# Kernel tuning notes

Hardware: AMD Instinct MI355X
Metric: run time of the kernel (lower is better)

The kernel has to match this reference:

```python
"""Hybrid YOCO-style autoregressive decoder trunk (DEPTH layers).

Layers 0..DEPTH//2-1 (self-decoder, mixer A): stick-breaking causal self-attention heads in parallel
with 4 memory cross-attention heads, then a causal ConvFFN. After the last A layer one shared K/V is
projected from the normalised residual stream; every later layer (cross-decoder, mixer B) uses its own
queries with dilated sliding-window attention (three (window, dilation) head groups with ALiBi,
combined by softmax denominators) over that shared K/V, in parallel with 4 memory heads, then a causal
ConvFFN. Pre-RMSNorm everywhere, plain residual adds, final RMSNorm.

Inputs: x (BATCH, SEQ, D_MODEL) float32, mem (BATCH, MEM_LEN, D_MODEL) float32, parameters.
Output: (BATCH, SEQ, D_MODEL).
"""
import jax, jax.numpy as jnp
from jax import lax

D_MODEL = 1024
BATCH = 32
SEQ = 2048
DEPTH = 2

MEM_LEN = 256
HEAD_DIM = 64
N_SB_HEADS = 12
N_MEM_HEADS = 4
DIL_GROUPS = ((128, 1), (512, 4), (2048, 16))
HEADS_PER_GROUP = 4
N_DIL_HEADS = HEADS_PER_GROUP * len(DIL_GROUPS)
SB_WIDTH = N_SB_HEADS * HEAD_DIM
MEM_WIDTH = N_MEM_HEADS * HEAD_DIM
DIL_WIDTH = N_DIL_HEADS * HEAD_DIM
D_FF = 2816
CONV_WIDTH = 3
Q_BLOCK = 128
N_A_LAYERS = DEPTH // 2
N_B_LAYERS = DEPTH - N_A_LAYERS
EPS = 1e-6
ALIBI_MAX_BIAS = 8.0


def rmsnorm(x, g):
    xf = x.astype(jnp.float32)
    y = xf * lax.rsqrt(jnp.mean(xf * xf, axis=-1, keepdims=True) + EPS)
    return (y * g.astype(jnp.float32)).astype(x.dtype)


def alibi_slopes(n):
    return 2.0 ** (-ALIBI_MAX_BIAS * jnp.arange(1, n + 1, dtype=jnp.float32) / n)


def _heads(t, n_heads):
    return t.reshape(t.shape[0], t.shape[1], n_heads, HEAD_DIM)


def stick_breaking_attention(q, k, v):
    '''q, k, v: (B, S, H, Dh). A[t,s] = beta[t,s] * prod_{s<j<t} (1 - beta[t,j]), s < t only.'''
    s_len = q.shape[1]
    scale = HEAD_DIM ** -0.5
    outs = []
    for blk in range(s_len // Q_BLOCK):
        q0 = blk * Q_BLOCK
        k_end = q0 + Q_BLOCK
        z = jnp.einsum('bqhd,bkhd->bhqk', q[:, q0:k_end], k[:, :k_end]).astype(jnp.float32) * scale
        t_pos = q0 + jnp.arange(Q_BLOCK)[:, None]
        s_pos = jnp.arange(k_end)[None, :]
        causal = s_pos < t_pos
        log_stay = jnp.where(causal, -jax.nn.softplus(z), 0.0)
        later = lax.cumsum(log_stay, axis=3, reverse=True) - log_stay
        w = jnp.where(causal, jnp.exp(jax.nn.log_sigmoid(z) + later), 0.0)
        outs.append(jnp.einsum('bhqk,bkhd->bqhd', w.astype(v.dtype), v[:, :k_end]))
    return jnp.concatenate(outs, axis=1)


def dilated_window_attention(q, k, v, slopes, window, dilation):
    '''Causal dilated sliding window: query t reads t, t-d, t-2d, ..., t-window.
    Keys are gathered by stride (residue classes mod d), then a banded block softmax with ALiBi.
    Returns output (B, S, H, Dh) and log softmax denominator (B, S, H).'''
    b, s_len, n_h, dh = q.shape
    w_sub = window // dilation
    blk = w_sub
    L = s_len // dilation
    nb = -(-L // blk)
    Lp = nb * blk

    def by_residue(t):
        return t.reshape(b, L, dilation, n_h, dh).transpose(0, 2, 1, 3, 4)

    qs, ks, vs = by_residue(q), by_residue(k), by_residue(v)
    qb = jnp.pad(qs, ((0, 0), (0, 0), (0, Lp - L), (0, 0), (0, 0))).reshape(b, dilation, nb, blk, n_h, dh)

    def key_blocks(t):
        tp = jnp.pad(t, ((0, 0), (0, 0), (blk, Lp - L), (0, 0), (0, 0)))
        prev = tp[:, :, :Lp].reshape(b, dilation, nb, blk, n_h, dh)
        cur = tp[:, :, blk:].reshape(b, dilation, nb, blk, n_h, dh)
        return jnp.concatenate([prev, cur], axis=3)

    kb, vb = key_blocks(ks), key_blocks(vs)
    sc = jnp.einsum('brnqhd,brnkhd->brnhqk', qb, kb).astype(jnp.float32) * dh ** -0.5
    n_idx = jnp.arange(nb)[:, None, None]
    i_idx = jnp.arange(blk)[None, :, None]
    j_idx = jnp.arange(2 * blk)[None, None, :]
    delta = i_idx + blk - j_idx
    valid = (delta >= 0) & (delta <= w_sub) & (n_idx * blk - blk + j_idx >= 0)
    bias = -slopes[None, :, None, None] * (delta * dilation).astype(jnp.float32)[:, None]
    sc = jnp.where(valid[:, None], sc + bias, -jnp.inf)
    m = jnp.max(sc, axis=-1, keepdims=True)
    p = jnp.exp(sc - m)
    denom = jnp.sum(p, axis=-1)
    o = jnp.einsum('brnhqk,brnkhd->brnqhd', p.astype(v.dtype), vb).astype(jnp.float32)
    o = o / jnp.moveaxis(denom, 3, 4)[..., None]
    lse = jnp.moveaxis(m[..., 0] + jnp.log(denom), 3, 4)

    def back(t):
        t = t.reshape((b, dilation, Lp) + t.shape[4:])[:, :, :L]
        t = jnp.swapaxes(t, 1, 2)
        return t.reshape((b, s_len) + t.shape[3:])

    return back(o).astype(q.dtype), back(lse)


def memory_branch(q_mem, mem, norm_mem, w_mem_kv):
    '''q_mem (B, S, MEM_WIDTH); mem (B, MEM_LEN, D). Full softmax over the memory tokens.'''
    k_m, v_m = jnp.split(rmsnorm(mem, norm_mem) @ w_mem_kv, 2, axis=-1)
    q, k, v = _heads(q_mem, N_MEM_HEADS), _heads(k_m, N_MEM_HEADS), _heads(v_m, N_MEM_HEADS)
    sc = jnp.einsum('bqhd,bkhd->bhqk', q, k).astype(jnp.float32) * HEAD_DIM ** -0.5
    p = jax.nn.softmax(sc, axis=-1)
    o = jnp.einsum('bhqk,bkhd->bqhd', p.astype(v.dtype), v)
    return o.reshape(q_mem.shape)


def conv_ffn(x, w_up, w_conv, w_down):
    '''Gated MLP with causal depthwise conv (width 3) between up-projection and activation.'''
    s_len = x.shape[1]
    u = x @ w_up
    up = jnp.pad(u, ((0, 0), (CONV_WIDTH - 1, 0), (0, 0)))
    c = w_conv[0] * up[:, 0:s_len]
    for j in range(1, CONV_WIDTH):
        c = c + w_conv[j] * up[:, j:j + s_len]
    a, g = jnp.split(c, 2, axis=-1)
    return (jax.nn.silu(g) * a) @ w_down


def self_decoder_layer(x, mem, norm_attn, w_in, w_out, norm_mem, w_mem_kv, norm_ffn, ffn_up, ffn_conv, ffn_down):
    b, s_len, _ = x.shape
    proj = rmsnorm(x, norm_attn) @ w_in
    q_sb, k_sb, v_sb, q_mem = jnp.split(proj, [SB_WIDTH, 2 * SB_WIDTH, 3 * SB_WIDTH], axis=-1)
    o_sb = stick_breaking_attention(_heads(q_sb, N_SB_HEADS), _heads(k_sb, N_SB_HEADS), _heads(v_sb, N_SB_HEADS))
    o_mem = memory_branch(q_mem, mem, norm_mem, w_mem_kv)
    x = x + jnp.concatenate([o_sb.reshape(b, s_len, SB_WIDTH), o_mem], axis=-1) @ w_out
    return x + conv_ffn(rmsnorm(x, norm_ffn), ffn_up, ffn_conv, ffn_down)


def cross_decoder_layer(x, k_sh, v_sh, mem, norm_attn, w_in, w_out, norm_mem, w_mem_kv, norm_ffn, ffn_up, ffn_conv, ffn_down):
    b, s_len, _ = x.shape
    proj = rmsnorm(x, norm_attn) @ w_in
    q_dil, q_mem = jnp.split(proj, [DIL_WIDTH], axis=-1)
    q_dil = _heads(q_dil, N_DIL_HEADS)
    slopes = alibi_slopes(N_DIL_HEADS)
    outs, lses = [], []
    for g, (window, dilation) in enumerate(DIL_GROUPS):
        hs = slice(g * HEADS_PER_GROUP, (g + 1) * HEADS_PER_GROUP)
        o_g, lse_g = dilated_window_attention(q_dil[:, :, hs], k_sh[:, :, hs], v_sh[:, :, hs], slopes[hs], window, dilation)
        outs.append(o_g)
        lses.append(lse_g)
    alpha = jax.nn.softmax(jnp.stack(lses, axis=0), axis=0)
    o_dil = jnp.concatenate([o * alpha[g][..., None].astype(o.dtype) for g, o in enumerate(outs)], axis=2)
    o_mem = memory_branch(q_mem, mem, norm_mem, w_mem_kv)
    x = x + jnp.concatenate([o_dil.reshape(b, s_len, DIL_WIDTH), o_mem], axis=-1) @ w_out
    return x + conv_ffn(rmsnorm(x, norm_ffn), ffn_up, ffn_conv, ffn_down)


def setup_inputs(seed: int = 0) -> dict:
    key = jax.random.key(seed)
    ks = jax.random.split(key, 24)

    def w(k, shape, fan_in):
        return jax.random.normal(k, shape, jnp.float32) * fan_in ** -0.5

    def gain(k, shape):
        return 1.0 + 0.02 * jax.random.normal(k, shape, jnp.float32)

    na, nb = N_A_LAYERS, N_B_LAYERS
    return {
        'x': jax.random.normal(ks[0], (BATCH, SEQ, D_MODEL), jnp.float32),
        'mem': jax.random.normal(ks[1], (BATCH, MEM_LEN, D_MODEL), jnp.float32),
        'a_norm_attn': gain(ks[2], (na, D_MODEL)),
        'a_w_in': w(ks[3], (na, D_MODEL, 3 * SB_WIDTH + MEM_WIDTH), D_MODEL),
        'a_w_out': w(ks[4], (na, SB_WIDTH + MEM_WIDTH, D_MODEL), SB_WIDTH + MEM_WIDTH),
        'a_norm_mem': gain(ks[5], (na, D_MODEL)),
        'a_w_mem_kv': w(ks[6], (na, D_MODEL, 2 * MEM_WIDTH), D_MODEL),
        'a_norm_ffn': gain(ks[7], (na, D_MODEL)),
        'a_ffn_up': w(ks[8], (na, D_MODEL, 2 * D_FF), D_MODEL),
        'a_ffn_conv': w(ks[9], (na, CONV_WIDTH, 2 * D_FF), CONV_WIDTH),
        'a_ffn_down': w(ks[10], (na, D_FF, D_MODEL), D_FF),
        'kv_norm': gain(ks[11], (D_MODEL,)),
        'w_kv_shared': w(ks[12], (D_MODEL, 2 * DIL_WIDTH), D_MODEL),
        'b_norm_attn': gain(ks[13], (nb, D_MODEL)),
        'b_w_in': w(ks[14], (nb, D_MODEL, DIL_WIDTH + MEM_WIDTH), D_MODEL),
        'b_w_out': w(ks[15], (nb, DIL_WIDTH + MEM_WIDTH, D_MODEL), DIL_WIDTH + MEM_WIDTH),
        'b_norm_mem': gain(ks[16], (nb, D_MODEL)),
        'b_w_mem_kv': w(ks[17], (nb, D_MODEL, 2 * MEM_WIDTH), D_MODEL),
        'b_norm_ffn': gain(ks[18], (nb, D_MODEL)),
        'b_ffn_up': w(ks[19], (nb, D_MODEL, 2 * D_FF), D_MODEL),
        'b_ffn_conv': w(ks[20], (nb, CONV_WIDTH, 2 * D_FF), CONV_WIDTH),
        'b_ffn_down': w(ks[21], (nb, D_FF, D_MODEL), D_FF),
        'final_norm': gain(ks[22], (D_MODEL,)),
    }


def reference(x, mem, a_norm_attn, a_w_in, a_w_out, a_norm_mem, a_w_mem_kv, a_norm_ffn, a_ffn_up, a_ffn_conv, a_ffn_down,
              kv_norm, w_kv_shared, b_norm_attn, b_w_in, b_w_out, b_norm_mem, b_w_mem_kv, b_norm_ffn, b_ffn_up, b_ffn_conv,
              b_ffn_down, final_norm):
    b, s_len, _ = x.shape
    h = x
    k_sh = None
    v_sh = None
    for layer in range(DEPTH):
        if layer < N_A_LAYERS:
            i = layer
            h = self_decoder_layer(h, mem, a_norm_attn[i], a_w_in[i], a_w_out[i], a_norm_mem[i], a_w_mem_kv[i],
                                   a_norm_ffn[i], a_ffn_up[i], a_ffn_conv[i], a_ffn_down[i])
            if layer == N_A_LAYERS - 1:
                k_flat, v_flat = jnp.split(rmsnorm(h, kv_norm) @ w_kv_shared, 2, axis=-1)
                k_sh = _heads(k_flat, N_DIL_HEADS)
                v_sh = _heads(v_flat, N_DIL_HEADS)
        else:
            j = layer - N_A_LAYERS
            h = cross_decoder_layer(h, k_sh, v_sh, mem, b_norm_attn[j], b_w_in[j], b_w_out[j], b_norm_mem[j],
                                    b_w_mem_kv[j], b_norm_ffn[j], b_ffn_up[j], b_ffn_conv[j], b_ffn_down[j])
    return rmsnorm(h, final_norm)
```

## Files before the change

kernel.hip:

```cpp
#include <hip/hip_runtime.h>
#include <hip/hip_cooperative_groups.h>
#include <cstdio>
#include <cstdint>
namespace cg = cooperative_groups;
namespace pg8 {
#define PG8_LAS __attribute__((address_space(3)))
typedef unsigned short bf16_t;
typedef short bf16x8 __attribute__((ext_vector_type(8)));
typedef float f32x4 __attribute__((ext_vector_type(4)));
typedef unsigned u32x4 __attribute__((ext_vector_type(4)));
constexpr int BM = 256, BK = 64, HALF = 128, HTB = HALF * BK * 2  , STAGE_BYTES = 8 * HTB, NXCD = 8, WGM = 8;

__host__ __device__ __forceinline__ int lds_byte(int r, int c) { const int st = (r >> 4) * 2 + (c >> 5), rr = r & 15, cc = c & 31, ob = rr * 64 + cc * 2; return st * 1024 + (ob ^ (((ob >> 9) & 1) << 5)); }
__host__ __device__ __forceinline__ void stage_rc(int b, int& R, int& C) { const int st = b / 1024, sb = b % 1024, swz = sb ^ (((sb >> 9) & 1) << 5); R = (st >> 1) * 16 + swz / 64; C = (st & 1) * 32 + (swz % 64) / 2; }
__host__ __device__ __forceinline__ int perm32(int rho) { const int n = rho >> 4, i = rho & 15; return 8 * (i >> 2) + 4 * n + (i & 3); }

struct Unit { int pm, pn; };
struct Gemm { const bf16_t* A; const bf16_t* Bt; int M, N, K; };

struct StaticOrder {
    int nM, nN, nwg, G, c;
    __host__ __device__ void init(int M, int N, int G_, int c_) { nM = M / BM; nN = N / BM; nwg = nM * nN; G = G_; c = c_; }
    __host__ __device__ bool next(int i, Unit& u) const {
        const long L = (long)i * G + c; if (L >= nwg) return false;
// ... 66 lines not shown
                    if (hb) { u32x4 w; w.x = cvt_pk_bf16(v0[0], v0[1]); w.y = cvt_pk_bf16(v0[2], v0[3]); w.z = cvt_pk_bf16(v1[0], v1[1]); w.w = cvt_pk_bf16(v1[2], v1[3]); *(u32x4*)(hb + o2) = w; }
                    if (outf) { *(f32x4*)(outf + o2) = v0; *(f32x4*)(outf + o2 + 4) = v1; } }
                ss += __shfl_xor(ss, 16); ss += __shfl_xor(ss, 32);
                if (fq == 0) ssp[(size_t)row * 16 + u.pn * 4 + wc] = ss; }
        }
    }
};
struct EpiConvGate {
    static constexpr bool PERM = true, AFTER_DRAIN = false;
    bf16_t* act; const float* ssp; const float* cw; float* side; PG8_LAS f32x4* X;
    __device__ __forceinline__ void operator()(const f32x4 (&acc)[2][2][4][2], const Unit& u, int wr, int wc, int fr, int fq) const {
        const int lane = threadIdx.x & 63, wid = wr * 4 + wc;
        const int rowb = u.pm * BM + wr * 64 + fr;
        float rs[2][4]; rows_rstd8(rs, ssp, rowb, fq);
        const int cn0 = u.pn * BM + wc * 32 + 8 * fq;
        if (fr >= 14) {
#pragma unroll
            for (int ai = 0; ai < 2; ++ai)
#pragma unroll
                for (int bj = 0; bj < 2; ++bj)
#pragma unroll
                    for (int n = 0; n < 2; ++n) { const f32x4 v = acc[ai][bj][3][n] * rs[ai][3];
                        X[((((wid * 2 + ai) * 2 + (fr - 14)) * 2 + bj) * 2 + n) * 4 + fq] = v;
                        if (ai == 1 && wr == 1) *(f32x4*)(side + ((size_t)u.pm * 4 + 2 + (fr - 14)) * 5632 + cn0 + bj * HALF + 4 * n) = v; }
        }
        if (wr == 0 && fr < 2) {
#pragma unroll
            for (int bj = 0; bj < 2; ++bj)
#pragma unroll
                for (int n = 0; n < 2; ++n) *(f32x4*)(side + ((size_t)u.pm * 4 + fr) * 5632 + cn0 + bj * HALF + 4 * n) = acc[0][bj][0][n] * rs[0][0];
        }
        asm volatile("s_waitcnt lgkmcnt(0)" ::: "memory"); __builtin_amdgcn_s_barrier(); asm volatile("" ::: "memory");
        const int fcol = u.pn * 128 + wc * 32 + 8 * fq;
#pragma unroll
        for (int n = 0; n < 2; ++n) {
            f32x4 w[3][2];
#pragma unroll
            for (int k = 0; k < 3; ++k)
#pragma unroll
                for (int bj = 0; bj < 2; ++bj) w[k][bj] = *(const f32x4*)(cw + k * 5632 + cn0 + bj * HALF + 4 * n);
#pragma unroll
            for (int ai = 0; ai < 2; ++ai) {
                const int q = 2 * ai + wr;
                f32x4 s1p[2], s2p[2];
                if (q == 0) { s1p[0] = s1p[1] = s2p[0] = s2p[1] = (f32x4){0.f, 0.f, 0.f, 0.f}; }
                else { const int pq = q - 1, pwid = (pq & 1) * 4 + wc, pai = pq >> 1;
#pragma unroll
                    for (int bj = 0; bj < 2; ++bj) { s1p[bj] = X[((((pwid * 2 + pai) * 2 + 1) * 2 + bj) * 2 + n) * 4 + fq]; s2p[bj] = X[((((pwid * 2 + pai) * 2 + (fr & 1)) * 2 + bj) * 2 + n) * 4 + fq]; } }
#pragma unroll
                for (int m = 0; m < 4; ++m) {
                    f32x4 c[2];
#pragma unroll
                    for (int bj = 0; bj < 2; ++bj) { const f32x4 cur = acc[ai][bj][m][n] * rs[ai][m]; f32x4 s1, s2;
#pragma unroll
                        for (int e = 0; e < 4; ++e) {
                            float a1, a2; const float ce = cur[e];
                            asm("s_nop 1\n\tv_mov_b32_dpp %0, %1 row_ror:1 row_mask:0xf bank_mask:0xf" : "=v"(a1) : "v"(ce));
                            asm("v_mov_b32_dpp %0, %1 row_ror:2 row_mask:0xf bank_mask:0xf" : "=v"(a2) : "v"(ce), "v"(a1));
                            s1[e] = a1; s2[e] = a2; }
                        const f32x4 p1 = (fr == 0) ? s1p[bj] : s1, p2 = (fr < 2) ? s2p[bj] : s2;
                        c[bj] = w[2][bj] * cur + w[1][bj] * p1 + w[0][bj] * p2; s1p[bj] = s1; s2p[bj] = s2; }
                    f32x4 o;
#pragma unroll
                    for (int e = 0; e < 4; ++e) { const float g = c[1][e]; const float sg = g * __builtin_amdgcn_rcpf(1.f + __builtin_amdgcn_exp2f(-1.4426950408889634f * g)); o[e] = c[0][e] * sg; }
                    u32x2 pk; pk.x = cvt_pk_bf16(o[0], o[1]); pk.y = cvt_pk_bf16(o[2], o[3]);
                    *(u32x2*)(act + (size_t)(rowb + ai * HALF + m * 16) * 2816 + fcol + 4 * n) = pk;
                    asm volatile("" ::: "memory");
                }
            }
        }
    }
};
template <class Epi, class Sched, bool ALIGN_EPI = false, bool SP2 = false>
__device__ __forceinline__ void gemm_phase(PG8_LAS unsigned char* lds, const Gemm g, const Sched& S, const Epi& E) {
    const int tid = threadIdx.x, wid = __builtin_amdgcn_readfirstlane(tid >> 6), lane = tid & 63, wr = wid >> 2, wc = wid & 3, fr = lane & 15, fq = lane >> 4;
    const int K = g.K, nt = K / BK;
    unsigned voffA[2], voffB[2];
#pragma unroll
    for (int i = 0; i < 2; ++i) { int R, C; stage_rc(tid * 16 + i * 8192, R, C); const int Rb = Epi::PERM ? ((R & ~31) + perm32(R & 31)) : R;
        voffA[i] = (unsigned)(R * K + C) * 2u; voffB[i] = (unsigned)(Rb * K + C) * 2u; }
    const size_t kstep = (size_t)(BK * 2);
    const size_t hstep = (size_t)HALF * K * 2;
    const size_t tstep = 2 * hstep;
    const unsigned ldsw = (unsigned)wid * 1024u;
    const int aoff = lds_byte(wr * 64 + fr, fq * 8), boff = lds_byte(wc * 32 + fr, fq * 8);
#define PG8_SA(b, h) (((b) * 2 + (h)) * HTB)
#define PG8_SB(b, h) ((4 + (b) * 2 + (h)) * HTB)
#define PG8_STAGE(bufoff, gbase, voff) do { _Pragma("unroll") for (int _i = 0; _i < 2; ++_i) \
        __builtin_amdgcn_global_load_lds((const unsigned*)((const char*)(gbase) + (voff)[_i]), (PG8_LAS unsigned*)(lds + (bufoff) + ldsw + _i * 8192), 16, 0, 0); } while (0)
#define PG8_LDA(dst, b, h) do { _Pragma("unroll") for (int m = 0; m < 4; ++m) _Pragma("unroll") for (int k = 0; k < 2; ++k) dst[m][k] = *(const PG8_LAS bf16x8*)(lds + PG8_SA(b, h) + aoff + m * 2048 + k * 1024); } while (0)
#define PG8_LDB(dst, b, h) do { _Pragma("unroll") for (int n = 0; n < 2; ++n) _Pragma("unroll") for (int k = 0; k < 2; ++k) dst[n][k] = *(const PG8_LAS bf16x8*)(lds + PG8_SB(b, h) + boff + n * 2048 + k * 1024); } while (0)
#define PG8_MMA(ai, bj, At, Bt) do { __builtin_amdgcn_s_setprio(1); _Pragma("unroll") for (int m = 0; m < 4; ++m) _Pragma("unroll") for (int n = 0; n < 2; ++n) _Pragma("unroll") for (int k = 0; k < 2; ++k) \
        acc[ai][bj][m][n] = __builtin_amdgcn_mfma_f32_16x16x32_bf16(Bt[n][k], At[m][k], acc[ai][bj][m][n], 0, 0, 0); __builtin_amdgcn_s_setprio(0); } while (0)
#define PG8_WAIT_V(n) asm volatile("s_waitcnt vmcnt(" #n ")" ::: "memory")
#define PG8_WAIT_L(n) asm volatile("s_waitcnt lgkmcnt(" #n ")" ::: "memory")
#define PG8_BAR __builtin_amdgcn_s_barrier()
#define PG8_SCHED __builtin_amdgcn_sched_barrier(0)
    Unit cur, nxt; int ui = 0;
    if (!S.next(0, cur)) return;
// ... 85 lines not shown
#undef PG8_MMA
#undef PG8_WAIT_V
#undef PG8_WAIT_L
#undef PG8_BAR
#undef PG8_SCHED
}
}
#define LAS __attribute__((address_space(3)))
typedef unsigned short bf16;
typedef short bf16x8 __attribute__((ext_vector_type(8)));
typedef float f32x4 __attribute__((ext_vector_type(4)));
typedef float f32x16 __attribute__((ext_vector_type(16)));
typedef unsigned u32x4 __attribute__((ext_vector_type(4)));
typedef unsigned u32x2 __attribute__((ext_vector_type(2)));
constexpr int NB = 32, SEQ = 2048, D = 1024, MTOK = NB * SEQ, MEML = 256, MMEM = NB * MEML, DFF = 2816, NUP = 2 * DFF, NPROJ = 2560;
constexpr float LOG2E = 1.4426950408889634f, QS = 0.125f * LOG2E;
constexpr size_t MiB = 1u << 20;
constexpr size_t WS_W1 = 0 * MiB, WS_W3 = 5 * MiB, WS_WM = 7 * MiB, WS_W4 = 9 * MiB, WS_W5 = 20 * MiB, WS_W6 = 26 * MiB, WS_W8 = 31 * MiB, WS_W9 = 33 * MiB, WS_W10 = 44 * MiB;
constexpr size_t WS_CWP = 50 * MiB, WS_SSPX = 51 * MiB, WS_SSP1 = 55 * MiB, WS_SSP2 = 59 * MiB, WS_SSP3 = 63 * MiB, WS_SSP4 = 67 * MiB, WS_SSPM = 71 * MiB;
constexpr size_t WS_LSE = 72 * MiB, WS_SIDE = 76 * MiB, WS_MEMB = 98 * MiB, WS_MEMKV = 114 * MiB, WS_HB = 130 * MiB, WS_PROJ = 258 * MiB, WS_ATT = 578 * MiB, WS_ACT = 258 * MiB, WS_CTL = 706 * MiB, CTL_BYTES = 16384, WS_END = 707 * MiB;
constexpr int NWAVES = 8, NTHREADS = 512;
constexpr int LDS_X_OFF = 131072, LDS_MISC_OFF = 131072 + 8192, LDS_BYTES = 147456;

__device__ __forceinline__ unsigned cvtpk(float lo, float hi) { unsigned r; asm volatile("v_cvt_pk_bf16_f32 %0, %1, %2" : "=v"(r) : "v"(lo), "v"(hi)); return r; }
__device__ __forceinline__ float wave_sum(float v) {
#pragma unroll
    for (int o = 1; o < 64; o <<= 1) v += __shfl_xor(v, o);
    return v;
}
__device__ __forceinline__ float ex2(float x) { return __builtin_amdgcn_exp2f(x); }
__device__ __forceinline__ float lg2(float x) { return __builtin_amdgcn_logf(x); }

namespace att {
constexpr int KT_BYTES = 64 * 144, VT_BYTES = 64 * 144, HEAD_BYTES = KT_BYTES + VT_BYTES, BUF_BYTES = 2 * HEAD_BYTES, FLAG_OFF = 2 * BUF_BYTES;
struct TileRegs { u32x4 k[2], v[2]; };
template <int NH> __device__ __forceinline__ void tile_load(TileRegs& t, const bf16* K, const bf16* V, int pitch, long tok0, int tstride, int tid) {
#pragma unroll
    for (int i = 0; i < NH; ++i) { const int cid = tid + NTHREADS * i, key = cid / (8 * NH), cc = cid % (8 * NH);
        const size_t off = (size_t)(tok0 + (long)key * tstride) * pitch + cc * 8;
        t.k[i] = *(const u32x4*)(K + off); t.v[i] = *(const u32x4*)(V + off); }
}
template <int NH> __device__ __forceinline__ void tile_store(const TileRegs& t, LAS unsigned char* lds, int tid) {
#pragma unroll
    for (int i = 0; i < NH; ++i) { const int cid = tid + NTHREADS * i, key = cid / (8 * NH), cc = cid % (8 * NH), h2 = cc / 8, c8 = cc % 8;
        *(LAS u32x4*)(lds + h2 * HEAD_BYTES + key * 144 + c8 * 16) = t.k[i];
        *(LAS u32x4*)(lds + h2 * HEAD_BYTES + KT_BYTES + key * 144 + c8 * 16) = t.v[i]; }
}
struct UDesc { const bf16* q; const bf16* K; const bf16* V; int pitch; long tok0; int tstride; int nh; };
__device__ __forceinline__ void unit_prefetch(TileRegs& t, bf16x8 (&qf)[4], const UDesc& d, int tid) {
    if (d.q) { const int hi = (tid >> 5) & 1;
        if (d.nh == 2) tile_load<2>(t, d.K, d.V, d.pitch, d.tok0, d.tstride, tid); else tile_load<1>(t, d.K, d.V, d.pitch, d.tok0, d.tstride, tid);
#pragma unroll
        for (int d0 = 0; d0 < 4; ++d0) qf[d0] = *(const bf16x8*)(d.q + d0 * 16 + hi * 8); }
}
template <bool BIAS = false> __device__ __forceinline__ void st_tile(f32x16 (&p)[2], const LAS unsigned char* kt, const bf16x8 (&qf)[4], int r32, int hi, float binit0 = 0.f, float bslope = 0.f) {
#pragma unroll
    for (int kh = 0; kh < 2; ++kh) { f32x16 a = {};
        if (BIAS) {
#pragma unroll
            for (int r = 0; r < 16; ++r) a[r] = __builtin_fmaf(bslope, (float)(32 * kh + 8 * (r >> 2) + (r & 3)), binit0); }
#pragma unroll
        for (int d0 = 0; d0 < 4; ++d0) { const bf16x8 kf = *(const LAS bf16x8*)(kt + (kh * 32 + r32) * 144 + d0 * 32 + hi * 16); a = __builtin_amdgcn_mfma_f32_32x32x16_bf16(kf, qf[d0], a, 0, 0, 0); }
        p[kh] = a; }
}
typedef short v4i16_t __attribute__((ext_vector_type(4)));
__device__ __forceinline__ v4i16_t vtr(const LAS unsigned char* p) { return __builtin_amdgcn_ds_read_tr16_b64_v4i16((LAS v4i16_t*)p); }
__device__ __forceinline__ void pv_tile(f32x16 (&o)[2], const LAS unsigned char* vt, const f32x16 (&p)[2], int lane) {
    const int l16 = lane & 15, g1 = (lane >> 4) & 1, hi = lane >> 5;
    const LAS unsigned char* vl = vt + (4 * hi + (l16 >> 2)) * 144 + (16 * g1 + 4 * (l16 & 3)) * 2;
#pragma unroll
    for (int kh = 0; kh < 2; ++kh)
#pragma unroll
        for (int a = 0; a < 2; ++a) { u32x4 pw; pw.x = cvtpk(p[kh][8 * a + 0], p[kh][8 * a + 1]); pw.y = cvtpk(p[kh][8 * a + 2], p[kh][8 * a + 3]); pw.z = cvtpk(p[kh][8 * a + 4], p[kh][8 * a + 5]); pw.w = cvtpk(p[kh][8 * a + 6], p[kh][8 * a + 7]);
            const bf16x8 pb = __builtin_bit_cast(bf16x8, pw);
#pragma unroll
            for (int dh = 0; dh < 2; ++dh) { const LAS unsigned char* vp = vl + (kh * 32 + 16 * a) * 144 + dh * 64;
                const v4i16_t lo = vtr(vp), hi4 = vtr(vp + 8 * 144);
                const bf16x8 va = (bf16x8){lo[0], lo[1], lo[2], lo[3], hi4[0], hi4[1], hi4[2], hi4[3]};
                o[dh] = __builtin_amdgcn_mfma_f32_32x32x16_bf16(va, pb, o[dh], 0, 0, 0); } }
}
__device__ __forceinline__ void store_o(bf16* op, const f32x16 (&o)[2], float sc, int hi) {
#pragma unroll
    for (int dh = 0; dh < 2; ++dh)
#pragma unroll
        for (int c = 0; c < 4; ++c) { u32x2 w; w.x = cvtpk(o[dh][4 * c] * sc, o[dh][4 * c + 1] * sc); w.y = cvtpk(o[dh][4 * c + 2] * sc, o[dh][4 * c + 3] * sc);
            *(u32x2*)(op + dh * 32 + 8 * c + 4 * hi) = w; }
}

constexpr float SB_DONE = 151.0f;
__device__ __forceinline__ void sb_unit(LAS unsigned char* lds, int& pb, TileRegs& tr, bf16x8 (&qf)[4], const UDesc& nxt, const bf16* PROJ, bf16* ATT, int b, int h, int qb, int tid) {
    const int lane = tid & 63, r32 = lane & 31, hi = lane >> 5, wid = __builtin_amdgcn_readfirstlane(tid >> 6);
    const long tokb = (long)b * SEQ; const int tq = qb * 256 + wid * 32 + r32;
    const bf16* Kb = PROJ + 768 + h * 64; const bf16* Vb = PROJ + 1536 + h * 64;
    f32x16 o[2]; o[0] = f32x16{}; o[1] = f32x16{};
    float carry = 0.f;
    const int kt_last = qb * 4 + 3, tq_min = qb * 256 + wid * 32, tq_max = tq_min + 31;
    TileRegs nx; bf16x8 qn[4];
    volatile LAS int* flags = (volatile LAS int*)(lds + FLAG_OFF);
    bool done = false; int par = 0;
    tile_store<1>(tr, lds + pb * BUF_BYTES, tid);
    tile_load<1>(tr, Kb, Vb, NPROJ, tokb + (kt_last - 1) * 64, 1, tid);
    unit_prefetch(nx, qn, nxt, tid);
    __syncthreads();
#pragma unroll 1
    for (int kt = kt_last; kt >= 0; --kt) {
        const LAS unsigned char* cur = lds + pb * BUF_BYTES;
        if (kt > 0) { tile_store<1>(tr, lds + (pb ^ 1) * BUF_BYTES, tid); if (kt > 1) tile_load<1>(tr, Kb, Vb, NPROJ, tokb + (kt - 2) * 64, 1, tid); }
        const int k0 = kt * 64;
        if (!done && k0 < tq_max) {
            f32x16 p[2]; st_tile(p, cur, qf, r32, hi);
            if (k0 + 63 >= tq_min) {
#pragma unroll
                for (int kh = 0; kh < 2; ++kh)
#pragma unroll
                    for (int r = 0; r < 16; ++r) { const int kpos = k0 + kh * 32 + 8 * (r >> 2) + 4 * hi + (r & 3); if (kpos >= tq) p[kh][r] = -1e30f; }
            }
            f32x16 l[2]; float gs[8];
#pragma unroll
            for (int kh = 0; kh < 2; ++kh) {
#pragma unroll
                for (int r = 0; r < 16; ++r) { float z; asm("v_min_f32 %0, %1, %2" : "=v"(z) : "v"(p[kh][r]), "v"(100.f)); p[kh][r] = z; l[kh][r] = lg2(1.f + ex2(z)); }
#pragma unroll
                for (int c = 0; c < 4; ++c) gs[kh * 4 + c] = (l[kh][4 * c] + l[kh][4 * c + 1]) + (l[kh][4 * c + 2] + l[kh][4 * c + 3]);
            }
            float pg[8], T[8], E[8];
#pragma unroll
            for (int j = 0; j < 8; ++j) { pg[j] = __shfl_xor(gs[j], 32); T[j] = gs[j] + pg[j]; }
            float st = 0.f;
#pragma unroll
            for (int j = 7; j >= 0; --j) { E[j] = carry + st + (hi == 0 ? pg[j] : 0.f); st += T[j]; }
            carry += st;
#pragma unroll
            for (int kh = 0; kh < 2; ++kh)
#pragma unroll
                for (int c = 0; c < 4; ++c) { float lat = E[kh * 4 + c];
#pragma unroll
                    for (int i = 3; i >= 0; --i) { const int r = 4 * c + i; lat += l[kh][r]; p[kh][r] = ex2(p[kh][r] - lat); } }
            pv_tile(o, cur + KT_BYTES, p, lane);
            done = __all(carry > SB_DONE);
        }
        if (lane == 0) flags[par * 8 + wid] = done ? 0 : 1;
        __syncthreads();
        pb ^= 1;
        int any = 0;
#pragma unroll
        for (int w = 0; w < 8; ++w) any |= flags[par * 8 + w];
        par ^= 1;
        if (!any) break;
    }
    store_o(ATT + (size_t)(tokb + tq) * D + h * 64, o, 1.f, hi);
    if (nxt.q) { tr = nx;
#pragma unroll
        for (int d0 = 0; d0 < 4; ++d0) qf[d0] = qn[d0]; }
}

template <int NH, bool MASKED>
__device__ __forceinline__ void sm_unit(LAS unsigned char* lds, int& pb, TileRegs& tr, bf16x8 (&qf)[4], const UDesc& nxt, const bf16* K, const bf16* V, int kvpitch, long ktok0, int kstride,
                                        int jt0, int irow, float slope2d, bf16* orow, float* lserow, int tid) {
    const int lane = tid & 63, r32 = lane & 31, hi = lane >> 5, wid = __builtin_amdgcn_readfirstlane(tid >> 6);
    const int h2 = (NH == 2) ? (wid >> 2) : 0, i0 = (NH == 2) ? (wid & 3) * 32 : wid * 32;
    f32x16 o[2]; o[0] = f32x16{}; o[1] = f32x16{};
    float m = -1e30f, lsum = 0.f;
    TileRegs nx; bf16x8 qn[4];
    tile_store<NH>(tr, lds + pb * BUF_BYTES, tid);
    if (jt0 < 3) tile_load<NH>(tr, K, V, kvpitch, ktok0 + (long)(jt0 + 1) * 64 * kstride, kstride, tid);
    unit_prefetch(nx, qn, nxt, tid);
    __syncthreads();
#pragma unroll 1
    for (int jt = jt0; jt < 4; ++jt) {
        const LAS unsigned char* cur = lds + pb * BUF_BYTES;
        if (jt < 3) { tile_store<NH>(tr, lds + (pb ^ 1) * BUF_BYTES, tid); if (jt < 2) tile_load<NH>(tr, K, V, kvpitch, ktok0 + (long)(jt + 2) * 64 * kstride, kstride, tid); }
        const int j0 = jt * 64;
        const bool active = !MASKED || ((j0 + 63 >= i0) && (j0 <= i0 + 159));
        if (active) {
            f32x16 p[2];
            st_tile<MASKED>(p, cur + h2 * HEAD_BYTES, qf, r32, hi, slope2d * (float)(j0 + 4 * hi), slope2d);
            if (MASKED && !((j0 >= i0 + 31) && (j0 + 63 <= i0 + 128))) {
                const int jb = j0 + 4 * hi - irow;
#pragma unroll
                for (int kh = 0; kh < 2; ++kh)
#pragma unroll
                    for (int r = 0; r < 16; ++r) { const int dj = jb + kh * 32 + 8 * (r >> 2) + (r & 3); if ((unsigned)dj > 128u) p[kh][r] = -1e30f; }
            }
            float tm = p[0][0];
#pragma unroll
            for (int kh = 0; kh < 2; ++kh)
#pragma unroll
                for (int r = 0; r < 16; ++r) tm = __builtin_fmaxf(tm, p[kh][r]);
            tm = __builtin_fmaxf(tm, __shfl_xor(tm, 32));
            const float mn = __builtin_fmaxf(m, tm), al = ex2(m - mn); m = mn;
            float s = 0.f;
#pragma unroll
            for (int kh = 0; kh < 2; ++kh)
#pragma unroll
                for (int r = 0; r < 16; ++r) { const float e = ex2(p[kh][r] - mn); p[kh][r] = e; s += e; }
            lsum = lsum * al + s;
#pragma unroll
            for (int dh = 0; dh < 2; ++dh)
#pragma unroll
                for (int r = 0; r < 16; ++r) o[dh][r] *= al;
            pv_tile(o, cur + h2 * HEAD_BYTES + KT_BYTES, p, lane);
        }
        __syncthreads();
        pb ^= 1;
    }
    const float lt = lsum + __shfl_xor(lsum, 32);
    store_o(orow, o, __builtin_amdgcn_rcpf(lt), hi);
    if (lserow && hi == 0) *lserow = m + lg2(lt) - slope2d * (float)(irow + 128);
    if (nxt.q) { tr = nx;
#pragma unroll
        for (int d0 = 0; d0 < 4; ++d0) qf[d0] = qn[d0]; }
}
}
#define XB_TMO      128
#define XB_XCNT(j)  (256  + 64 * (j))
#define XB_XSUB(j)  (1280 + 64 * (j))
#define XB_XGEN(j)  (2304 + 64 * (j))
#define XB_TOP      3328
#define XB_TOPGEN   3392
#define XCD_BAR_WORDS 3456
#define XB_SPIN_CAP (1u << 18)

__device__ __forceinline__ unsigned xb_ld(unsigned* p)              { return __hip_atomic_load(p, __ATOMIC_RELAXED, __HIP_MEMORY_SCOPE_AGENT); }
__device__ __forceinline__ unsigned xb_add(unsigned* p, unsigned v) { return __hip_atomic_fetch_add(p, v, __ATOMIC_RELAXED, __HIP_MEMORY_SCOPE_AGENT); }
__device__ __forceinline__ unsigned xb_xcc_id() { return (unsigned)__builtin_amdgcn_s_getreg((3 << 11) | 20) & 0xFu; }
#define XB_SPIN(cond, bar) do { unsigned _sp = 0; while (cond) { __builtin_amdgcn_s_sleep(1); \
    if ((++_sp & 255u) == 0u) { if (xb_ld(&(bar)[XB_TMO])) break; if (_sp > XB_SPIN_CAP) { atomicAdd(&(bar)[XB_TMO], 1u); break; } } } } while (0)

struct XcdBarrier {
    unsigned* bar; unsigned x;
    volatile LAS unsigned* st;
};

__device__ __forceinline__ XcdBarrier xcd_barrier_post(unsigned* bar, volatile LAS unsigned* st) {
    XcdBarrier b; b.bar = bar; b.x = xb_xcc_id(); b.st = st;
    if (threadIdx.x == 0) (void)xb_add(&bar[XB_XCNT(b.x)], 1u);
    return b;
// ... 112 lines not shown
#define DO_W(SRC, KK, NN, GAIN, KIND, DST, ROFF) do { constexpr int nblk = (NN) / 32, cnt = ((KK) / 64) * nblk; \
            const float* W = (const float*)args.in[SRC]; const float* gain = (GAIN) >= 0 ? (const float*)args.in[(GAIN) >= 0 ? (GAIN) : 0] : nullptr; bf16* WT = (bf16*)(ws + (DST)); \
            const int first = (gw - base % NGW + NGW) % NGW; \
            for (int r = first; r < cnt; r += NGW) { const int kb = r / nblk, nb = r % nblk, k0 = 64 * kb, n0 = 32 * nb; float cs = 1.f; int drow0 = (ROFF) + n0; \
                if ((KIND) == 1) cs = (n0 < 768 || n0 >= 2304) ? QS : 1.f; else if ((KIND) == 2) cs = QS; \
                else if ((KIND) == 3) { const int half = n0 / DFF, j = n0 % DFF; drow0 = 256 * (j / 128) + 128 * half + (j % 128); } \
                transpose_item(W, (KK), (NN), WT, k0, n0, drow0, gain, cs, scr, lane); } \
            base += cnt; } while (0)
        DO_W(3, D, NPROJ, 2, 1, WS_W1, 0); DO_W(4, D, D, -1, 0, WS_W3, 0); DO_W(6, D, 512, 5, 0, WS_WM, 0); DO_W(17, D, 512, 16, 0, WS_WM, 512);
        DO_W(8, D, NUP, 7, 3, WS_W4, 0); DO_W(10, DFF, D, -1, 0, WS_W5, 0); DO_W(12, D, 1536, 11, 0, WS_W6, 0); DO_W(14, D, D, 13, 2, WS_W6, 1536);
        DO_W(15, D, D, -1, 0, WS_W8, 0); DO_W(19, D, NUP, 18, 3, WS_W9, 0); DO_W(21, DFF, D, -1, 0, WS_W10, 0);
#undef DO_W
        for (int i = bx * NTHREADS + tid; i < 2 * 3 * NUP; i += G * NTHREADS) { const int layer = i / (3 * NUP), r = i % (3 * NUP), k = r / NUP, cn = r % NUP, pn = cn / 256, half = (cn >> 7) & 1, cc = cn & 127;
            const float* cv = (const float*)args.in[layer == 0 ? 9 : 20]; CWP[i] = cv[k * NUP + half * DFF + 128 * pn + cc]; }
        for (int m = gw * 4; m < MTOK + MMEM; m += NGW * 4) {
            if (m < MTOK) row_prep<4>(x + (size_t)m * D, HB + (size_t)m * D, SSPX + (size_t)m * 16, lane);
            else { const int r = m - MTOK; row_prep<4>(mem + (size_t)r * D, MEMB + (size_t)r * D, SSPM + (size_t)r * 16, lane); }
        }
    }
    SEAM(0);
    if (IN(1)) {
        { pg8::Gemm g{HB, W1, MTOK, NPROJ, D}; pg8::StaticOrder S; S.init(MTOK, NPROJ, G, bx); pg8::EpiScaleBf16 E{PROJ, NPROJ, SSPX};
          pg8::gemm_phase<pg8::EpiScaleBf16, pg8::StaticOrder, true, true>(lds, g, S, E); }
        { pg8::Gemm g{MEMB, WM, MMEM, D, D}; pg8::StaticOrder S; S.init(MMEM, D, G, (bx + 128) % G); pg8::EpiScaleBf16 E{MEMKV, D, SSPM};
          pg8::gemm_phase<pg8::EpiScaleBf16, pg8::StaticOrder, true, true>(lds, g, S, E); }
    }
    SEAM(1);
    if (IN(2)) {
#define P2_DESC(dd, uu) do { const int u_ = (uu); if (u_ >= 4096) { (dd).q = nullptr; } else if (u_ < 3072) { const int bh_ = u_ >> 3, qb_ = ((u_ & 7) + (u_ >> 8)) & 7, b_ = bh_ / 12, h_ = bh_ % 12; \
                const size_t tok_ = (size_t)b_ * SEQ + qb_ * 256 + wave * 32 + (lane & 31); (dd).q = PROJ + tok_ * NPROJ + h_ * 64; (dd).K = PROJ + 768 + h_ * 64; (dd).V = PROJ + 1536 + h_ * 64; (dd).pitch = NPROJ; \
                (dd).tok0 = (long)b_ * SEQ + (qb_ * 4 + 3) * 64; (dd).tstride = 1; (dd).nh = 1; } \
            else { const int v_ = u_ - 3072, b_ = v_ >> 5, hm_ = (v_ >> 3) & 3, qb_ = v_ & 7; const size_t tok_ = (size_t)b_ * SEQ + qb_ * 256 + wave * 32 + (lane & 31); \
                (dd).q = PROJ + tok_ * NPROJ + 2304 + hm_ * 64; (dd).K = MEMKV + hm_ * 64; (dd).V = MEMKV + 256 + hm_ * 64; (dd).pitch = D; (dd).tok0 = (long)b_ * MEML; (dd).tstride = 1; (dd).nh = 1; } } while (0)
        att::TileRegs tr; bf16x8 qf[4]; att::UDesc dn; int pb = 0;
        P2_DESC(dn, bx); att::unit_prefetch(tr, qf, dn, tid);
        for (int u = bx; u < 4096; u += G) {
            P2_DESC(dn, u + G);
            if (u < 3072) { const int bh = u >> 3, qb = ((u & 7) + (u >> 8)) & 7; att::sb_unit(lds, pb, tr, qf, dn, PROJ, ATT, bh / 12, bh % 12, qb, tid); }
            else { const int v = u - 3072, b = v >> 5, hm = (v >> 3) & 3, qb = v & 7; const size_t tok = (size_t)b * SEQ + qb * 256 + wave * 32 + (lane & 31);
                att::sm_unit<1, false>(lds, pb, tr, qf, dn, MEMKV + hm * 64, MEMKV + 256 + hm * 64, D, (long)b * MEML, 1, 0, 0, 0.f, ATT + tok * D + 768 + hm * 64, nullptr, tid); }
        }
#undef P2_DESC
    }
    SEAM(2);
    if (IN(3)) { pg8::Gemm g{ATT, W3, MTOK, D, D}; pg8::StaticOrder S; S.init(MTOK, D, G, bx); pg8::EpiResid E{HB, HB, nullptr, SSP1};
        pg8::gemm_phase<pg8::EpiResid, pg8::StaticOrder, true, true>(lds, g, S, E); }
    SEAM(3);
    if (IN(4)) { pg8::Gemm g{HB, W4, MTOK, NUP, D}; pg8::StaticOrder S; S.init(MTOK, NUP, G, bx); pg8::EpiConvGate E{ACT, SSP1, CWP, SIDE, (PG8_LAS pg8::f32x4*)(lds + LDS_X_OFF)};
        pg8::gemm_phase<pg8::EpiConvGate, pg8::StaticOrder, true, true>(lds, g, S, E); }
    SEAM(4);
#define FIXUP(cwl) do { const float* cw_ = (cwl); \
        for (int i = bx * NTHREADS + tid; i < 256 * 2 * (DFF / 4); i += G * NTHREADS) { const int pm = i / (2 * (DFF / 4)), r = i % (2 * (DFF / 4)), t = r / (DFF / 4), j = (r % (DFF / 4)) * 4, cn = 256 * (j >> 7) + (j & 127); \
            f32x4 c2[2]; \
            _Pragma("unroll") for (int hf = 0; hf < 2; ++hf) { const int c = cn + 128 * hf; const float* sd = SIDE + (size_t)pm * 4 * NUP + c; \
                const f32x4 u0 = *(const f32x4*)sd, u1 = *(const f32x4*)(sd + NUP); f32x4 um1 = {0.f, 0.f, 0.f, 0.f}, um2 = {0.f, 0.f, 0.f, 0.f}; if (pm & 7) { um2 = *(const f32x4*)(sd - 2 * NUP); um1 = *(const f32x4*)(sd - NUP); } \
                const f32x4 w0 = *(const f32x4*)(cw_ + c), w1 = *(const f32x4*)(cw_ + NUP + c), w2 = *(const f32x4*)(cw_ + 2 * NUP + c); \
                c2[hf] = (t == 0) ? (w2 * u0 + w1 * um1 + w0 * um2) : (w2 * u1 + w1 * u0 + w0 * um1); } \
            f32x4 o_; \
            _Pragma("unroll") for (int e = 0; e < 4; ++e) { const float g = c2[1][e], sg = g * __builtin_amdgcn_rcpf(1.f + ex2(-LOG2E * g)); o_[e] = c2[0][e] * sg; } \
            u32x2 pk; pk.x = cvtpk(o_[0], o_[1]); pk.y = cvtpk(o_[2], o_[3]); *(u32x2*)(ACT + (size_t)(pm * 256 + t) * DFF + j) = pk; } } while (0)
    if (IN(5)) FIXUP(CWP);
    SEAM(5);
    if (IN(6)) { pg8::Gemm g{ACT, W5, MTOK, D, DFF}; pg8::StaticOrder S; S.init(MTOK, D, G, bx); pg8::EpiResid E{HB, HB, nullptr, SSP2};
        pg8::gemm_phase<pg8::EpiResid, pg8::StaticOrder, true, true>(lds, g, S, E); }
    SEAM(6);
    if (IN(7)) { pg8::Gemm g{HB, W6, MTOK, NPROJ, D}; pg8::StaticOrder S; S.init(MTOK, NPROJ, G, bx); pg8::EpiScaleBf16 E{PROJ, NPROJ, SSP2};
        pg8::gemm_phase<pg8::EpiScaleBf16, pg8::StaticOrder, true, true>(lds, g, S, E); }
    SEAM(7);
    if (IN(8)) {
#define P8_DEC(uu) const int hp_ = (uu) & 1, rn_ = ((uu) >> 1) & 15, g_ = ((uu) >> 5) % 3, b_ = (uu) / 96; \
            const int d_ = (g_ == 0) ? 1 : (g_ == 1) ? 4 : 16, res_ = (g_ == 0) ? 0 : (g_ == 1) ? (rn_ >> 2) : rn_, n_ = (g_ == 0) ? rn_ : (g_ == 1) ? (rn_ & 3) : 0; \
            const int head_ = g_ * 4 + hp_ * 2 + (wave >> 2), i_ = (wave & 3) * 32 + (lane & 31), jt0_ = (n_ == 0) ? 2 : 0; \
            const size_t tok_ = (size_t)b_ * SEQ + (size_t)(n_ * 128 + i_) * d_ + res_; const long ktok0_ = (long)b_ * SEQ + (long)(n_ - 1) * 128 * d_ + res_; \
            const bf16* Kp_ = PROJ + (g_ * 4 + hp_ * 2) * 64; const bf16* Vp_ = Kp_ + 768;
#define P8_DESC(dd, uu) do { const int u_ = (uu); if (u_ >= 4096) { (dd).q = nullptr; } else if (u_ < 3072) { P8_DEC(u_) \
                (dd).q = PROJ + tok_ * NPROJ + 1536 + head_ * 64; (dd).K = Kp_; (dd).V = Vp_; (dd).pitch = NPROJ; (dd).tok0 = ktok0_ + (long)jt0_ * 64 * d_; (dd).tstride = d_; (dd).nh = 2; } \
            else { const int v_ = u_ - 3072, b_ = v_ >> 5, hm_ = (v_ >> 3) & 3, qb_ = v_ & 7; const size_t tok_ = (size_t)b_ * SEQ + qb_ * 256 + wave * 32 + (lane & 31); \
                (dd).q = PROJ + tok_ * NPROJ + 2304 + hm_ * 64; (dd).K = MEMKV + 512 + hm_ * 64; (dd).V = MEMKV + 768 + hm_ * 64; (dd).pitch = D; (dd).tok0 = (long)b_ * MEML; (dd).tstride = 1; (dd).nh = 1; } } while (0)
        att::TileRegs tr; bf16x8 qf[4]; att::UDesc dn; int pb = 0;
        P8_DESC(dn, bx); att::unit_prefetch(tr, qf, dn, tid);
        for (int u = bx; u < 4096; u += G) {
            P8_DESC(dn, u + G);
            if (u < 3072) { P8_DEC(u)
                const float slope2d = ex2(-8.f * (float)(head_ + 1) / 12.f) * LOG2E * (float)d_;
                att::sm_unit<2, true>(lds, pb, tr, qf, dn, Kp_, Vp_, NPROJ, ktok0_, d_, jt0_, i_, slope2d, ATT + tok_ * D + head_ * 64, LSE + tok_ * 12 + head_, tid); }
            else { const int v = u - 3072, b = v >> 5, hm = (v >> 3) & 3, qb = v & 7; const size_t tok = (size_t)b * SEQ + qb * 256 + wave * 32 + (lane & 31);
                att::sm_unit<1, false>(lds, pb, tr, qf, dn, MEMKV + 512 + hm * 64, MEMKV + 768 + hm * 64, D, (long)b * MEML, 1, 0, 0, 0.f, ATT + tok * D + 768 + hm * 64, nullptr, tid); }
        }
#undef P8_DESC
#undef P8_DEC
    }
    SEAM(8);
    if (IN(9)) {
        for (int i0 = bx * NTHREADS + tid; i0 < MTOK * 96; i0 += 4 * G * NTHREADS) {
            u32x4 v[4]; float al[4];
#pragma unroll
            for (int k = 0; k < 4; ++k) { const int i = i0 + k * G * NTHREADS; if (i < MTOK * 96) v[k] = *(const u32x4*)(ATT + (size_t)(i / 96) * D + (i % 96) * 8); }
#pragma unroll
            for (int k = 0; k < 4; ++k) { const int i = i0 + k * G * NTHREADS; al[k] = 0.f; if (i < MTOK * 96) { const int row = i / 96, head = (i % 96) >> 3, hg = head & 3;
                const float* ls = LSE + (size_t)row * 12 + hg; const float l0 = ls[0], l1 = ls[4], l2 = ls[8], mx = __builtin_fmaxf(l0, __builtin_fmaxf(l1, l2));
                const float e0 = ex2(l0 - mx), e1 = ex2(l1 - mx), e2 = ex2(l2 - mx); const float mine = (head < 4) ? e0 : (head < 8) ? e1 : e2; al[k] = mine * __builtin_amdgcn_rcpf(e0 + e1 + e2); } }
#pragma unroll
            for (int k = 0; k < 4; ++k) { const int i = i0 + k * G * NTHREADS; if (i < MTOK * 96) { u32x4 w = v[k];
#pragma unroll
                for (int e = 0; e < 4; ++e) { const float a = __uint_as_float(w[e] << 16) * al[k], b2 = __uint_as_float(w[e] & 0xffff0000u) * al[k]; w[e] = cvtpk(a, b2); }
                *(u32x4*)(ATT + (size_t)(i / 96) * D + (i % 96) * 8) = w; } }
        }
    }
    SEAM(9);
    if (IN(10)) { pg8::Gemm g{ATT, W8, MTOK, D, D}; pg8::StaticOrder S; S.init(MTOK, D, G, bx); pg8::EpiResid E{HB, HB, nullptr, SSP3};
        pg8::gemm_phase<pg8::EpiResid, pg8::StaticOrder, true, true>(lds, g, S, E); }
    SEAM(10);
    if (IN(11)) { pg8::Gemm g{HB, W9, MTOK, NUP, D}; pg8::StaticOrder S; S.init(MTOK, NUP, G, bx); pg8::EpiConvGate E{ACT, SSP3, CWP + 3 * NUP, SIDE, (PG8_LAS pg8::f32x4*)(lds + LDS_X_OFF)};
        pg8::gemm_phase<pg8::EpiConvGate, pg8::StaticOrder, true, true>(lds, g, S, E); }
    SEAM(11);
    if (IN(12)) FIXUP(CWP + 3 * NUP);
    SEAM(12);
    if (IN(13)) { pg8::Gemm g{ACT, W10, MTOK, D, DFF}; pg8::StaticOrder S; S.init(MTOK, D, G, bx); pg8::EpiResid E{HB, HB, nullptr, SSP4};
        pg8::gemm_phase<pg8::EpiResid, pg8::StaticOrder, true, true>(lds, g, S, E); }
    SEAM(13);
// ... 49 lines not shown
```

Baseline: 4.020 ms.

## Single-buffer attention K/V tiles and widen ConvFFN activation stores

New measurement: 3.960 ms, median of 2. About the same (-1.5%).

```diff
diff --git a/kernel.hip b/kernel.hip
--- a/kernel.hip
+++ b/kernel.hip
@@ -122,6 +122,7 @@
         }
         asm volatile("s_waitcnt lgkmcnt(0)" ::: "memory"); __builtin_amdgcn_s_barrier(); asm volatile("" ::: "memory");
         const int fcol = u.pn * 128 + wc * 32 + 8 * fq;
+        u32x2 keep[2][4];
 #pragma unroll
         for (int n = 0; n < 2; ++n) {
             f32x4 w[3][2];
@@ -154,7 +155,8 @@
 #pragma unroll
                     for (int e = 0; e < 4; ++e) { const float g = c[1][e]; const float sg = g * __builtin_amdgcn_rcpf(1.f + __builtin_amdgcn_exp2f(-1.4426950408889634f * g)); o[e] = c[0][e] * sg; }
                     u32x2 pk; pk.x = cvt_pk_bf16(o[0], o[1]); pk.y = cvt_pk_bf16(o[2], o[3]);
-                    *(u32x2*)(act + (size_t)(rowb + ai * HALF + m * 16) * 2816 + fcol + 4 * n) = pk;
+                    if (n == 0) keep[ai][m] = pk;
+                    else { u32x4 w4; w4.x = keep[ai][m].x; w4.y = keep[ai][m].y; w4.z = pk.x; w4.w = pk.y; *(u32x4*)(act + (size_t)(rowb + ai * HALF + m * 16) * 2816 + fcol) = w4; }
                     asm volatile("" ::: "memory");
                 }
             }
@@ -306,7 +308,7 @@
 __device__ __forceinline__ float lg2(float x) { return __builtin_amdgcn_logf(x); }
 
 namespace att {
-constexpr int KT_BYTES = 64 * 144, VT_BYTES = 64 * 144, HEAD_BYTES = KT_BYTES + VT_BYTES, BUF_BYTES = 2 * HEAD_BYTES, FLAG_OFF = 2 * BUF_BYTES;
+constexpr int KT_BYTES = 64 * 144, VT_BYTES = 64 * 144, HEAD_BYTES = KT_BYTES + VT_BYTES, FLAG_OFF = 2 * HEAD_BYTES;
 struct TileRegs { u32x4 k[2], v[2]; };
 template <int NH> __device__ __forceinline__ void tile_load(TileRegs& t, const bf16* K, const bf16* V, int pitch, long tok0, int tstride, int tid) {
 #pragma unroll
@@ -362,7 +364,7 @@
 }
 
 constexpr float SB_DONE = 151.0f;
-__device__ __forceinline__ void sb_unit(LAS unsigned char* lds, int& pb, TileRegs& tr, bf16x8 (&qf)[4], const UDesc& nxt, const bf16* PROJ, bf16* ATT, int b, int h, int qb, int tid) {
+__device__ __forceinline__ void sb_unit(LAS unsigned char* lds, TileRegs& tr, bf16x8 (&qf)[4], const UDesc& nxt, const bf16* PROJ, bf16* ATT, int b, int h, int qb, int tid) {
     const int lane = tid & 63, r32 = lane & 31, hi = lane >> 5, wid = __builtin_amdgcn_readfirstlane(tid >> 6);
     const long tokb = (long)b * SEQ; const int tq = qb * 256 + wid * 32 + r32;
     const bf16* Kb = PROJ + 768 + h * 64; const bf16* Vb = PROJ + 1536 + h * 64;
@@ -371,18 +373,20 @@
     const int kt_last = qb * 4 + 3, tq_min = qb * 256 + wid * 32, tq_max = tq_min + 31;
     TileRegs nx; bf16x8 qn[4];
     volatile LAS int* flags = (volatile LAS int*)(lds + FLAG_OFF);
-    bool done = false; int par = 0;
-    tile_store<1>(tr, lds + pb * BUF_BYTES, tid);
-    tile_load<1>(tr, Kb, Vb, NPROJ, tokb + (kt_last - 1) * 64, 1, tid);
-    unit_prefetch(nx, qn, nxt, tid);
-    __syncthreads();
-#pragma unroll 1
+    bool done = false;
     for (int kt = kt_last; kt >= 0; --kt) {
-        const LAS unsigned char* cur = lds + pb * BUF_BYTES;
-        if (kt > 0) { tile_store<1>(tr, lds + (pb ^ 1) * BUF_BYTES, tid); if (kt > 1) tile_load<1>(tr, Kb, Vb, NPROJ, tokb + (kt - 2) * 64, 1, tid); }
+        __syncthreads();
+        if (kt != kt_last) { int any = 0;
+#pragma unroll
+            for (int w = 0; w < 8; ++w) any |= flags[w];
+            if (!any) break; }
+        tile_store<1>(tr, lds, tid);
+        if (kt > 0) tile_load<1>(tr, Kb, Vb, NPROJ, tokb + (kt - 1) * 64, 1, tid);
+        if (kt == kt_last) unit_prefetch(nx, qn, nxt, tid);
+        __syncthreads();
         const int k0 = kt * 64;
         if (!done && k0 < tq_max) {
-            f32x16 p[2]; st_tile(p, cur, qf, r32, hi);
+            f32x16 p[2]; st_tile(p, lds, qf, r32, hi);
             if (k0 + 63 >= tq_min) {
 #pragma unroll
                 for (int kh = 0; kh < 2; ++kh)
@@ -410,17 +414,10 @@
                 for (int c = 0; c < 4; ++c) { float lat = E[kh * 4 + c];
 #pragma unroll
                     for (int i = 3; i >= 0; --i) { const int r = 4 * c + i; lat += l[kh][r]; p[kh][r] = ex2(p[kh][r] - lat); } }
-            pv_tile(o, cur + KT_BYTES, p, lane);
+            pv_tile(o, lds + KT_BYTES, p, lane);
             done = __all(carry > SB_DONE);
         }
-        if (lane == 0) flags[par * 8 + wid] = done ? 0 : 1;
-        __syncthreads();
-        pb ^= 1;
-        int any = 0;
-#pragma unroll
-        for (int w = 0; w < 8; ++w) any |= flags[par * 8 + w];
-        par ^= 1;
-        if (!any) break;
+        if (lane == 0) flags[wid] = done ? 0 : 1;
     }
     store_o(ATT + (size_t)(tokb + tq) * D + h * 64, o, 1.f, hi);
     if (nxt.q) { tr = nx;
@@ -429,26 +426,24 @@
 }
 
 template <int NH, bool MASKED>
-__device__ __forceinline__ void sm_unit(LAS unsigned char* lds, int& pb, TileRegs& tr, bf16x8 (&qf)[4], const UDesc& nxt, const bf16* K, const bf16* V, int kvpitch, long ktok0, int kstride,
+__device__ __forceinline__ void sm_unit(LAS unsigned char* lds, TileRegs& tr, bf16x8 (&qf)[4], const UDesc& nxt, const bf16* K, const bf16* V, int kvpitch, long ktok0, int kstride,
                                         int jt0, int irow, float slope2d, bf16* orow, float* lserow, int tid) {
     const int lane = tid & 63, r32 = lane & 31, hi = lane >> 5, wid = __builtin_amdgcn_readfirstlane(tid >> 6);
     const int h2 = (NH == 2) ? (wid >> 2) : 0, i0 = (NH == 2) ? (wid & 3) * 32 : wid * 32;
     f32x16 o[2]; o[0] = f32x16{}; o[1] = f32x16{};
     float m = -1e30f, lsum = 0.f;
     TileRegs nx; bf16x8 qn[4];
-    tile_store<NH>(tr, lds + pb * BUF_BYTES, tid);
-    if (jt0 < 3) tile_load<NH>(tr, K, V, kvpitch, ktok0 + (long)(jt0 + 1) * 64 * kstride, kstride, tid);
-    unit_prefetch(nx, qn, nxt, tid);
-    __syncthreads();
-#pragma unroll 1
     for (int jt = jt0; jt < 4; ++jt) {
-        const LAS unsigned char* cur = lds + pb * BUF_BYTES;
-        if (jt < 3) { tile_store<NH>(tr, lds + (pb ^ 1) * BUF_BYTES, tid); if (jt < 2) tile_load<NH>(tr, K, V, kvpitch, ktok0 + (long)(jt + 2) * 64 * kstride, kstride, tid); }
+        __syncthreads();
+        tile_store<NH>(tr, lds, tid);
+        if (jt < 3) tile_load<NH>(tr, K, V, kvpitch, ktok0 + (long)(jt + 1) * 64 * kstride, kstride, tid);
+        if (jt == jt0) unit_prefetch(nx, qn, nxt, tid);
+        __syncthreads();
         const int j0 = jt * 64;
         const bool active = !MASKED || ((j0 + 63 >= i0) && (j0 <= i0 + 159));
         if (active) {
             f32x16 p[2];
-            st_tile<MASKED>(p, cur + h2 * HEAD_BYTES, qf, r32, hi, slope2d * (float)(j0 + 4 * hi), slope2d);
+            st_tile<MASKED>(p, lds + h2 * HEAD_BYTES, qf, r32, hi, slope2d * (float)(j0 + 4 * hi), slope2d);
             if (MASKED && !((j0 >= i0 + 31) && (j0 + 63 <= i0 + 128))) {
                 const int jb = j0 + 4 * hi - irow;
 #pragma unroll
@@ -473,10 +468,8 @@
             for (int dh = 0; dh < 2; ++dh)
 #pragma unroll
                 for (int r = 0; r < 16; ++r) o[dh][r] *= al;
-            pv_tile(o, cur + h2 * HEAD_BYTES + KT_BYTES, p, lane);
-        }
-        __syncthreads();
-        pb ^= 1;
+            pv_tile(o, lds + h2 * HEAD_BYTES + KT_BYTES, p, lane);
+        }
     }
     const float lt = lsum + __shfl_xor(lsum, 32);
     store_o(orow, o, __builtin_amdgcn_rcpf(lt), hi);
@@ -655,13 +648,13 @@
                 (dd).tok0 = (long)b_ * SEQ + (qb_ * 4 + 3) * 64; (dd).tstride = 1; (dd).nh = 1; } \
             else { const int v_ = u_ - 3072, b_ = v_ >> 5, hm_ = (v_ >> 3) & 3, qb_ = v_ & 7; const size_t tok_ = (size_t)b_ * SEQ + qb_ * 256 + wave * 32 + (lane & 31); \
                 (dd).q = PROJ + tok_ * NPROJ + 2304 + hm_ * 64; (dd).K = MEMKV + hm_ * 64; (dd).V = MEMKV + 256 + hm_ * 64; (dd).pitch = D; (dd).tok0 = (long)b_ * MEML; (dd).tstride = 1; (dd).nh = 1; } } while (0)
-        att::TileRegs tr; bf16x8 qf[4]; att::UDesc dn; int pb = 0;
+        att::TileRegs tr; bf16x8 qf[4]; att::UDesc dn;
         P2_DESC(dn, bx); att::unit_prefetch(tr, qf, dn, tid);
         for (int u = bx; u < 4096; u += G) {
             P2_DESC(dn, u + G);
-            if (u < 3072) { const int bh = u >> 3, qb = ((u & 7) + (u >> 8)) & 7; att::sb_unit(lds, pb, tr, qf, dn, PROJ, ATT, bh / 12, bh % 12, qb, tid); }
+            if (u < 3072) { const int bh = u >> 3, qb = ((u & 7) + (u >> 8)) & 7; att::sb_unit(lds, tr, qf, dn, PROJ, ATT, bh / 12, bh % 12, qb, tid); }
             else { const int v = u - 3072, b = v >> 5, hm = (v >> 3) & 3, qb = v & 7; const size_t tok = (size_t)b * SEQ + qb * 256 + wave * 32 + (lane & 31);
-                att::sm_unit<1, false>(lds, pb, tr, qf, dn, MEMKV + hm * 64, MEMKV + 256 + hm * 64, D, (long)b * MEML, 1, 0, 0, 0.f, ATT + tok * D + 768 + hm * 64, nullptr, tid); }
+                att::sm_unit<1, false>(lds, tr, qf, dn, MEMKV + hm * 64, MEMKV + 256 + hm * 64, D, (long)b * MEML, 1, 0, 0, 0.f, ATT + tok * D + 768 + hm * 64, nullptr, tid); }
         }
 #undef P2_DESC
     }
@@ -700,15 +693,15 @@
                 (dd).q = PROJ + tok_ * NPROJ + 1536 + head_ * 64; (dd).K = Kp_; (dd).V = Vp_; (dd).pitch = NPROJ; (dd).tok0 = ktok0_ + (long)jt0_ * 64 * d_; (dd).tstride = d_; (dd).nh = 2; } \
             else { const int v_ = u_ - 3072, b_ = v_ >> 5, hm_ = (v_ >> 3) & 3, qb_ = v_ & 7; const size_t tok_ = (size_t)b_ * SEQ + qb_ * 256 + wave * 32 + (lane & 31); \
                 (dd).q = PROJ + tok_ * NPROJ + 2304 + hm_ * 64; (dd).K = MEMKV + 512 + hm_ * 64; (dd).V = MEMKV + 768 + hm_ * 64; (dd).pitch = D; (dd).tok0 = (long)b_ * MEML; (dd).tstride = 1; (dd).nh = 1; } } while (0)
-        att::TileRegs tr; bf16x8 qf[4]; att::UDesc dn; int pb = 0;
+        att::TileRegs tr; bf16x8 qf[4]; att::UDesc dn;
         P8_DESC(dn, bx); att::unit_prefetch(tr, qf, dn, tid);
         for (int u = bx; u < 4096; u += G) {
             P8_DESC(dn, u + G);
             if (u < 3072) { P8_DEC(u)
                 const float slope2d = ex2(-8.f * (float)(head_ + 1) / 12.f) * LOG2E * (float)d_;
-                att::sm_unit<2, true>(lds, pb, tr, qf, dn, Kp_, Vp_, NPROJ, ktok0_, d_, jt0_, i_, slope2d, ATT + tok_ * D + head_ * 64, LSE + tok_ * 12 + head_, tid); }
+                att::sm_unit<2, true>(lds, tr, qf, dn, Kp_, Vp_, NPROJ, ktok0_, d_, jt0_, i_, slope2d, ATT + tok_ * D + head_ * 64, LSE + tok_ * 12 + head_, tid); }
             else { const int v = u - 3072, b = v >> 5, hm = (v >> 3) & 3, qb = v & 7; const size_t tok = (size_t)b * SEQ + qb * 256 + wave * 32 + (lane & 31);
-                att::sm_unit<1, false>(lds, pb, tr, qf, dn, MEMKV + 512 + hm * 64, MEMKV + 768 + hm * 64, D, (long)b * MEML, 1, 0, 0, 0.f, ATT + tok * D + 768 + hm * 64, nullptr, tid); }
+                att::sm_unit<1, false>(lds, tr, qf, dn, MEMKV + 512 + hm * 64, MEMKV + 768 + hm * 64, D, (long)b * MEML, 1, 0, 0, 0.f, ATT + tok * D + 768 + hm * 64, nullptr, tid); }
         }
 #undef P8_DESC
 #undef P8_DEC
```
